# Performance work log

Measured on AMD Instinct MI355X. Metric: run time of the kernel, lower is better.

## Reference

```python
"""Hybrid decoder layer (Hymba-style parallel head groups) with adaLN conditioning.

One layer = macaron SwiGLU half-step -> parallel token mixing (differential-attention
head group || multi-head-latent-attention head group, one combined input projection,
concatenated outputs, one output projection) -> macaron SwiGLU half-step -> final RMSNorm.
Every sub-layer: pre-RMSNorm, adaLN shift/scale on its input, adaLN gate on its output.

Inputs:  x (BATCH, SEQ, D_MODEL) f32, c (BATCH, D_MODEL) f32, positions (BATCH, SEQ) int32,
         per-layer parameters stacked on a leading DEPTH axis, final_norm (D_MODEL,).
Output:  (BATCH, SEQ, D_MODEL).
"""
import math
import jax, jax.numpy as jnp
from jax import lax

D_MODEL = 1024
BATCH = 16
SEQ = 2048
DEPTH = 1

MIX_WIDTH = D_MODEL
DIFF_HEADS = 4
DIFF_HEAD_DIM = 64
DIFF_V_DIM = 2 * DIFF_HEAD_DIM
DIFF_WIDTH = DIFF_HEADS * DIFF_V_DIM
MLA_HEADS = 4
MLA_NOPE_DIM = 64
MLA_ROPE_DIM = 32
MLA_QK_DIM = MLA_NOPE_DIM + MLA_ROPE_DIM
MLA_V_DIM = (MIX_WIDTH - DIFF_WIDTH) // MLA_HEADS
MLA_WIDTH = MLA_HEADS * MLA_V_DIM
MLA_Q_RANK = 384
MLA_KV_RANK = 256
DIFF_QK_COLS = DIFF_HEADS * 2 * DIFF_HEAD_DIM
DIFF_V_COLS = DIFF_WIDTH
IN_SPLITS = (DIFF_QK_COLS,
             2 * DIFF_QK_COLS,
             2 * DIFF_QK_COLS + DIFF_V_COLS,
             2 * DIFF_QK_COLS + DIFF_V_COLS + MLA_Q_RANK,
             2 * DIFF_QK_COLS + DIFF_V_COLS + MLA_Q_RANK + MLA_KV_RANK)
IN_COLS = 2 * DIFF_QK_COLS + DIFF_V_COLS + MLA_Q_RANK + MLA_KV_RANK + MLA_ROPE_DIM
D_FF = 2816
ROPE_THETA = 10000.0
NORM_EPS = 1e-6
Q_BLOCK = 128
N_MOD = 9


def lambda_init_fn(layer_idx):
    return 0.8 - 0.6 * math.exp(-0.3 * layer_idx)


def rmsnorm(x, g):
    x32 = x.astype(jnp.float32)
    y = x32 * lax.rsqrt(jnp.mean(x32 * x32, axis=-1, keepdims=True) + NORM_EPS)
    return y.astype(x.dtype) * g


def modulate(xn, shift, scale):
    return xn * (1 + scale) + shift


def swiglu(x, w_gate, w_up, w_down):
    return (jax.nn.silu(x @ w_gate) * (x @ w_up)) @ w_down


def rope_tables(positions, dim):
    inv_freq = ROPE_THETA ** (-jnp.arange(0, dim, 2, dtype=jnp.float32) / dim)
    ang = positions.astype(jnp.float32)[..., None] * inv_freq
    return jnp.cos(ang), jnp.sin(ang)


def apply_rope(x, cos, sin):
    shape = cos.shape[:2] + (1,) * (x.ndim - 3) + cos.shape[-1:]
    cos = cos.reshape(shape).astype(x.dtype)
    sin = sin.reshape(shape).astype(x.dtype)
    x1, x2 = jnp.split(x, 2, axis=-1)
    return jnp.concatenate([x1 * cos - x2 * sin, x2 * cos + x1 * sin], axis=-1)


def causal_block_attention(q, k, v, scale, combine):
    """q, k: (B, S, H, M, Dk) with M softmax maps per head; v: (B, S, H, Dv).
    combine maps probabilities (B, H, M, Qb, Kb) -> value weights (B, H, Qb, Kb).
    Sweeps 128-query blocks; block i only reads keys [0, (i+1)*128)."""
    S = q.shape[1]
    outs = []
    for i in range(S // Q_BLOCK):
        q0 = i * Q_BLOCK
        kend = q0 + Q_BLOCK
        qb = q[:, q0:kend]
        kb = k[:, :kend]
        vb = v[:, :kend]
        s = jnp.einsum('bqhmd,bkhmd->bhmqk', qb, kb,
                       preferred_element_type=jnp.float32) * scale
        causal = (q0 + jnp.arange(Q_BLOCK))[:, None] >= jnp.arange(kend)[None, :]
        s = jnp.where(causal, s, jnp.finfo(jnp.float32).min)
        p = jax.nn.softmax(s, axis=-1)
        w = combine(p).astype(v.dtype)
        outs.append(jnp.einsum('bhqk,bkhd->bqhd', w, vb))
    return jnp.concatenate(outs, axis=1)


def hybrid_mixer(h, cos_d, sin_d, cos_r, sin_r, layer_idx,
                 w_in, lq1, lk1, lq2, lk2, diff_subln,
                 mla_q_norm, mla_w_uq, mla_kv_norm, mla_w_ukv, mla_out_norm, w_out):
    B, S, _ = h.shape
    proj = h @ w_in
    dq, dk, dv, cq, ckv, kr = jnp.split(proj, IN_SPLITS, axis=-1)

    dq = apply_rope(dq.reshape(B, S, DIFF_HEADS, 2, DIFF_HEAD_DIM), cos_d, sin_d)
    dk = apply_rope(dk.reshape(B, S, DIFF_HEADS, 2, DIFF_HEAD_DIM), cos_d, sin_d)
    dv = dv.reshape(B, S, DIFF_HEADS, DIFF_V_DIM)
    lam_init = lambda_init_fn(layer_idx)
    f32 = jnp.float32
    lam = (jnp.exp(jnp.sum(lq1.astype(f32) * lk1.astype(f32)))
           - jnp.exp(jnp.sum(lq2.astype(f32) * lk2.astype(f32))) + lam_init)
    od = causal_block_attention(dq, dk, dv, DIFF_HEAD_DIM ** -0.5,
                                lambda p: p[:, :, 0] - lam * p[:, :, 1])
    od = rmsnorm(od, diff_subln) * (1 - lam_init)
    od = od.reshape(B, S, DIFF_WIDTH)

    cq = rmsnorm(cq, mla_q_norm)
    q = (cq @ mla_w_uq).reshape(B, S, MLA_HEADS, MLA_QK_DIM)
    q_nope, q_rope = jnp.split(q, [MLA_NOPE_DIM], axis=-1)
    q_rope = apply_rope(q_rope, cos_r, sin_r)
    ckv = rmsnorm(ckv, mla_kv_norm)
    kv = (ckv @ mla_w_ukv).reshape(B, S, MLA_HEADS, MLA_NOPE_DIM + MLA_V_DIM)
    k_nope, mv = jnp.split(kv, [MLA_NOPE_DIM], axis=-1)
    kr = apply_rope(kr, cos_r, sin_r)
    kr = jnp.broadcast_to(kr[:, :, None, :], (B, S, MLA_HEADS, MLA_ROPE_DIM))
    qm = jnp.concatenate([q_nope, q_rope], axis=-1)[:, :, :, None, :]
    km = jnp.concatenate([k_nope, kr], axis=-1)[:, :, :, None, :]
    om = causal_block_attention(qm, km, mv, MLA_QK_DIM ** -0.5, lambda p: p[:, :, 0])
    om = rmsnorm(om.reshape(B, S, MLA_WIDTH), mla_out_norm)

    return jnp.concatenate([od, om], axis=-1) @ w_out


def setup_inputs(seed: int = 0) -> dict:
    key = jax.random.key(seed)
    ks = iter(jax.random.split(key, 40))
    nrm = lambda shape, s: jax.random.normal(next(ks), shape, jnp.float32) * s
    gain = lambda shape: 1.0 + nrm(shape, 0.02)
    D, L = D_MODEL, DEPTH
    offs = jax.random.randint(next(ks), (BATCH, 1), 0, 1024, dtype=jnp.int32)
    positions = offs + jnp.arange(SEQ, dtype=jnp.int32)[None, :]
    return {
        "x": nrm((BATCH, SEQ, D), 1.0),
        "c": nrm((BATCH, D), 1.0),
        "positions": positions,
        "w_ada": nrm((L, D, N_MOD * D), D ** -0.5),
        "b_ada": nrm((L, N_MOD * D), 0.02),
        "ffn1_norm": gain((L, D)),
        "ffn1_w_gate": nrm((L, D, D_FF), D ** -0.5),
        "ffn1_w_up": nrm((L, D, D_FF), D ** -0.5),
        "ffn1_w_down": nrm((L, D_FF, D), D_FF ** -0.5),
        "mix_norm": gain((L, D)),
        "w_in": nrm((L, D, IN_COLS), D ** -0.5),
        "diff_lambda_q1": nrm((L, DIFF_HEAD_DIM), 0.1),
        "diff_lambda_k1": nrm((L, DIFF_HEAD_DIM), 0.1),
        "diff_lambda_q2": nrm((L, DIFF_HEAD_DIM), 0.1),
        "diff_lambda_k2": nrm((L, DIFF_HEAD_DIM), 0.1),
        "diff_subln": gain((L, DIFF_V_DIM)),
        "mla_q_norm": gain((L, MLA_Q_RANK)),
        "mla_w_uq": nrm((L, MLA_Q_RANK, MLA_HEADS * MLA_QK_DIM), MLA_Q_RANK ** -0.5),
        "mla_kv_norm": gain((L, MLA_KV_RANK)),
        "mla_w_ukv": nrm((L, MLA_KV_RANK, MLA_HEADS * (MLA_NOPE_DIM + MLA_V_DIM)), MLA_KV_RANK ** -0.5),
        "mla_out_norm": gain((L, MLA_WIDTH)),
        "w_out": nrm((L, MIX_WIDTH, D), MIX_WIDTH ** -0.5),
        "ffn2_norm": gain((L, D)),
        "ffn2_w_gate": nrm((L, D, D_FF), D ** -0.5),
        "ffn2_w_up": nrm((L, D, D_FF), D ** -0.5),
        "ffn2_w_down": nrm((L, D_FF, D), D_FF ** -0.5),
        "final_norm": gain((D,)),
    }


def reference(x, c, positions, w_ada, b_ada,
              ffn1_norm, ffn1_w_gate, ffn1_w_up, ffn1_w_down,
              mix_norm, w_in, diff_lambda_q1, diff_lambda_k1, diff_lambda_q2, diff_lambda_k2,
              diff_subln, mla_q_norm, mla_w_uq, mla_kv_norm, mla_w_ukv, mla_out_norm, w_out,
              ffn2_norm, ffn2_w_gate, ffn2_w_up, ffn2_w_down, final_norm):
    B, S, D = x.shape
    cos_d, sin_d = rope_tables(positions, DIFF_HEAD_DIM)
    cos_r, sin_r = rope_tables(positions, MLA_ROPE_DIM)
    c_act = jax.nn.silu(c)
    h = x
    for l in range(DEPTH):
        mod = (c_act @ w_ada[l] + b_ada[l]).reshape(B, N_MOD, D)[:, :, None, :]
        sh1, sc1, g1, sh2, sc2, g2, sh3, sc3, g3 = [mod[:, j] for j in range(N_MOD)]
        u = modulate(rmsnorm(h, ffn1_norm[l]), sh1, sc1)
        h = h + 0.5 * g1 * swiglu(u, ffn1_w_gate[l], ffn1_w_up[l], ffn1_w_down[l])
        u = modulate(rmsnorm(h, mix_norm[l]), sh2, sc2)
        h = h + g2 * hybrid_mixer(u, cos_d, sin_d, cos_r, sin_r, l,
                                  w_in[l], diff_lambda_q1[l], diff_lambda_k1[l],
                                  diff_lambda_q2[l], diff_lambda_k2[l], diff_subln[l],
                                  mla_q_norm[l], mla_w_uq[l], mla_kv_norm[l], mla_w_ukv[l],
                                  mla_out_norm[l], w_out[l])
        u = modulate(rmsnorm(h, ffn2_norm[l]), sh3, sc3)
        h = h + 0.5 * g3 * swiglu(u, ffn2_w_gate[l], ffn2_w_up[l], ffn2_w_down[l])
    return rmsnorm(h, final_norm)
```

## Files before the change

kernel.hip:

```cpp
#include <hip/hip_runtime.h>
#include <hip/hip_cooperative_groups.h>
#include <cstdio>
#include <cstdint>
namespace cg = cooperative_groups;
namespace pg8 {
#define PG8_LAS __attribute__((address_space(3)))
typedef unsigned short bf16_t;
typedef short bf16x8 __attribute__((ext_vector_type(8)));
typedef float f32x4 __attribute__((ext_vector_type(4)));
typedef unsigned u32x4 __attribute__((ext_vector_type(4)));
constexpr int BM = 256, BK = 64, HALF = 128, HTB = HALF * BK * 2  , STAGE_BYTES = 8 * HTB, NXCD = 8, WGM = 8;

__host__ __device__ __forceinline__ int lds_byte(int r, int c) { const int st = (r >> 4) * 2 + (c >> 5), rr = r & 15, cc = c & 31, ob = rr * 64 + cc * 2; return st * 1024 + (ob ^ (((ob >> 9) & 1) << 5)); }
__host__ __device__ __forceinline__ void stage_rc(int b, int& R, int& C) { const int st = b / 1024, sb = b % 1024, swz = sb ^ (((sb >> 9) & 1) << 5); R = (st >> 1) * 16 + swz / 64; C = (st & 1) * 32 + (swz % 64) / 2; }
__host__ __device__ __forceinline__ int perm32(int rho) { const int n = rho >> 4, i = rho & 15; return 8 * (i >> 2) + 4 * n + (i & 3); }

struct Unit { int pm, pn; };
struct Gemm { const bf16_t* A; const bf16_t* Bt; int M, N, K; };

struct StaticOrder {
    int nM, nN, nwg, G, c;
    __host__ __device__ void init(int M, int N, int G_, int c_) { nM = M / BM; nN = N / BM; nwg = nM * nN; G = G_; c = c_; }
    __host__ __device__ bool next(int i, Unit& u) const {
        const long L = (long)i * G + c; if (L >= nwg) return false;
// ... 132 lines not shown
#define REP_ATT 1
#endif
#ifndef REP_P2
#define REP_P2 1
#endif
#ifndef REP_P1
#define REP_P1 1
#endif
#ifndef REP_P3
#define REP_P3 1
#endif
#ifndef REP_P5
#define REP_P5 1
#endif
#ifndef REP_P0
#define REP_P0 1
#endif
#ifndef GEMM_SP2
#define GEMM_SP2 true
#endif
#ifndef REP_P6
#define REP_P6 1
#endif
#ifndef EXTRA_SYNC
#define EXTRA_SYNC 0
#endif
constexpr int BATCH = 16, SEQ = 2048, DM = 1024, M = BATCH * SEQ, DFF = 2816, NMOD = 9 * DM;
constexpr float NORM_EPS = 1e-6f;
constexpr float LOG2E = 1.4426950408889634f;
constexpr float QSC_DIFF = 0.125f * LOG2E;
constexpr float QSC_MLA = 0.10206207261596577f * LOG2E;

constexpr size_t MiB = 1u << 20;
constexpr size_t WS_CTL = 0, WS_LAM = 4096, WS_MODF = 1 * MiB, WS_COSD = 2 * MiB, WS_SIND = 6 * MiB, WS_COSR = 10 * MiB, WS_SINR = 12 * MiB;
constexpr size_t WS_SSCQ = 14 * MiB, WS_SSCKV = 15 * MiB, WS_SSOM = 15 * MiB + 512 * 1024;
constexpr size_t WS_WGU1 = 16 * MiB, WS_WD1 = 27 * MiB, WS_WGU2 = 33 * MiB, WS_WD2 = 44 * MiB, WS_WIN = 50 * MiB, WS_WOUT = 55 * MiB, WS_WUQ = 57 * MiB, WS_WUKV = 58 * MiB;
constexpr size_t WS_U = 64 * MiB, WS_HID = 128 * MiB;
constexpr size_t WS_DQ = 128 * MiB, WS_DK = 160 * MiB, WS_DV = 192 * MiB, WS_CQ = 224 * MiB, WS_CKV = 248 * MiB, WS_KR = 264 * MiB, WS_MQ = 266 * MiB, WS_MK = 290 * MiB, WS_MV = 306 * MiB;
constexpr size_t WS_CV1 = 61 * MiB, WS_CV2 = 62 * MiB, WS_U3 = 338 * MiB, WS_HB = 402 * MiB, WS_END = 466 * MiB, WS_XBUF = 59 * MiB, WS_PCNT = 65536;
static_assert(WS_HID + (size_t)M * DFF * 2 <= WS_END && WS_MV + (size_t)M * 512 * 2 <= WS_END, "ws map");


__device__ __forceinline__ int lane_id() { int l; asm volatile("v_mbcnt_lo_u32_b32 %0, -1, 0\n\tv_mbcnt_hi_u32_b32 %0, -1, %0" : "=v"(l)); return l; }
namespace pg8 {
typedef unsigned u32x2 __attribute__((ext_vector_type(2)));
__device__ __forceinline__ u32x4 pack8(const f32x4 a, const f32x4 b) { u32x4 w; w.x = cvt_pk_bf16(a[0], a[1]); w.y = cvt_pk_bf16(a[2], a[3]); w.z = cvt_pk_bf16(b[0], b[1]); w.w = cvt_pk_bf16(b[2], b[3]); return w; }
__device__ __forceinline__ u32x2 pack4(const f32x4 a) { u32x2 w; w.x = cvt_pk_bf16(a[0], a[1]); w.y = cvt_pk_bf16(a[2], a[3]); return w; }
__device__ __forceinline__ float silu_f(float g) { return g * __builtin_amdgcn_rcpf(1.f + __builtin_amdgcn_exp2f(-LOG2E * g)); }
__device__ __forceinline__ float sumsq4(const f32x4 a) { return (a[0] * a[0] + a[1] * a[1]) + (a[2] * a[2] + a[3] * a[3]); }

__device__ __forceinline__ void deferred_norm_fixup(f32x4 (&acc)[2][2][4][2], const Unit& u, int wr, int wc, int fr, int fq, const float* ssh, const float* cv, int ncols) {
    const int row0 = u.pm * BM + wr * 64 + fr;
    const float* cb = cv + (size_t)(u.pm >> 3) * ncols + u.pn * BM + wc * 32 + 8 * fq;
    f32x4 c[2][2], st[2][4];
#pragma unroll
    for (int bj = 0; bj < 2; ++bj)
#pragma unroll
        for (int n = 0; n < 2; ++n) c[bj][n] = *(const f32x4*)(cb + bj * HALF + n * 4);
#pragma unroll
    for (int ai = 0; ai < 2; ++ai)
#pragma unroll
        for (int m = 0; m < 4; ++m) st[ai][m] = *(const f32x4*)(ssh + (size_t)(row0 + ai * HALF + m * 16) * 4);
#pragma unroll
    for (int ai = 0; ai < 2; ++ai)
#pragma unroll
        for (int m = 0; m < 4; ++m) {
            const float r = __builtin_amdgcn_rsqf(((st[ai][m][0] + st[ai][m][1]) + (st[ai][m][2] + st[ai][m][3])) * (1.f / DM) + NORM_EPS);
#pragma unroll
            for (int bj = 0; bj < 2; ++bj)
#pragma unroll
                for (int n = 0; n < 2; ++n) acc[ai][bj][m][n] = acc[ai][bj][m][n] * r + c[bj][n];
        }
}
template <bool DEFER> struct EpiSwiGLU {
    static constexpr bool PERM = true, AFTER_DRAIN = false, MIDK = false;
    bf16_t* O; int ldc; const float* ssh; const float* cv;
    __device__ __forceinline__ void operator()(f32x4 (&acc)[2][2][4][2], const Unit& u, int wr, int wc, int fr, int fq) const {
        if (DEFER) deferred_norm_fixup(acc, u, wr, wc, fr, fq, ssh, cv, 2 * DFF);
        const int row0 = u.pm * BM + wr * 64 + fr, col0 = u.pn * HALF + wc * 32 + 8 * fq;
#pragma unroll
        for (int ai = 0; ai < 2; ++ai)
#pragma unroll
            for (int m = 0; m < 4; ++m) {
                bf16_t* rowp = O + (size_t)(row0 + ai * HALF + m * 16) * ldc + col0;
                f32x4 h0, h1;
#pragma unroll
                for (int i = 0; i < 4; ++i) { h0[i] = silu_f(acc[ai][0][m][0][i]) * acc[ai][1][m][0][i]; h1[i] = silu_f(acc[ai][0][m][1][i]) * acc[ai][1][m][1][i]; }
                *(u32x4*)rowp = pack8(h0, h1);
            }
    }
};
struct EpiResid {
    static constexpr bool PERM = false, AFTER_DRAIN = false, MIDK = false;
    const float* base; float* out; const float* gate;
    __device__ __forceinline__ void operator()(const f32x4 (&acc)[2][2][4][2], const Unit& u, int wr, int wc, int fr, int fq) const {
        const int row0 = u.pm * BM + wr * 64 + fr, col0 = u.pn * BM + wc * 32 + 4 * fq;
        const float* gv = gate + (size_t)(u.pm >> 3) * NMOD + col0;
        f32x4 g[2][2];
#pragma unroll
        for (int bj = 0; bj < 2; ++bj)
#pragma unroll
            for (int n = 0; n < 2; ++n) g[bj][n] = *(const f32x4*)(gv + bj * HALF + n * 16);
#pragma unroll
        for (int ai = 0; ai < 2; ++ai)
#pragma unroll
            for (int m = 0; m < 4; ++m) {
                const size_t off = (size_t)(row0 + ai * HALF + m * 16) * DM + col0;
#pragma unroll
                for (int bj = 0; bj < 2; ++bj)
#pragma unroll
                    for (int n = 0; n < 2; ++n) { const f32x4 b = *(const f32x4*)(base + off + bj * HALF + n * 16); *(f32x4*)(out + off + bj * HALF + n * 16) = b + g[bj][n] * acc[ai][bj][m][n]; }
            }
    }
};
template <int FINAL, int BASE_BF16, int OUT_BF16, bool MIDK_ = false> struct EpiResidNorm {
    static constexpr bool PERM = true, AFTER_DRAIN = false, MIDK = MIDK_;
    const void* base_; void* out_; const float* modf; int gslot, sslot; bf16_t* U; const float* fn; float* xbuf; unsigned* cnt; unsigned want; PG8_LAS unsigned char* ldsx; const float* ssq;
    __device__ __forceinline__ void midk(f32x4 (&acc)[2][2][4][2], const Unit& u, int wr, int fr) const {
#pragma unroll
        for (int ai = 0; ai < 2; ++ai)
#pragma unroll
            for (int m = 0; m < 4; ++m) { const f32x4 s4 = *(const f32x4*)(ssq + (size_t)(u.pm * BM + ai * HALF + wr * 64 + m * 16 + fr) * 4);
                const float r = __builtin_amdgcn_rsqf(((s4[0] + s4[1]) + (s4[2] + s4[3])) * (1.f / 512.f) + NORM_EPS);
#pragma unroll
// ... 246 lines not shown
struct PassArgs { const bf16_t* Q; int pq; const bf16_t* K1; int pk1; const bf16_t* K2; int pk2; const bf16_t* V; int pv; };

template <int DQK>
__device__ __forceinline__ void flash_pass(f32x16 (&o)[4], float& l_out, const PassArgs& a, int q0, LAS unsigned char* lds, int tid, int wid, int lane) {
    const int r32 = lane & 31, hi = lane >> 5;
    bf16x8 qr[DQK / 16];
    { const bf16_t* qp = a.Q + (size_t)(q0 + wid * 32 + r32) * a.pq + hi * 8;
#pragma unroll
      for (int d0 = 0; d0 < DQK / 16; ++d0) qr[d0] = *(const bf16x8*)(qp + d0 * 16); }
    const unsigned kgo0 = (unsigned)(lane * a.pk1 + wid * 8) * 2u, kgo1 = (unsigned)(lane * a.pk2 + (wid & 3) * 8) * 2u;
    const size_t kstep0 = (size_t)(64 * a.pk1) * 2, kstep1 = (size_t)(64 * a.pk2) * 2, vstep = (size_t)(64 * a.pv) * 2;
    unsigned vgo[2];
#pragma unroll
    for (int i = 0; i < 2; ++i) { const int p = wid + 8 * i; vgo[i] = (unsigned)((16 * (p & 3) + (lane >> 2)) * a.pv + (4 * (p >> 2) + (lane & 3)) * 8) * 2u; }
    const int NT = (q0 + 256) >> 6;
    const int wq_lo = q0 + wid * 32, qrow = wq_lo + r32;
    float m_ref = -1e30f, l_run = 0.f;
#pragma unroll
    for (int db = 0; db < 4; ++db)
#pragma unroll
        for (int r = 0; r < 16; ++r) o[db][r] = 0.f;
    const unsigned kfo = (unsigned)(hi * 1024 + r32 * 16);
    const unsigned vfo = (unsigned)((4 * hi + ((lane & 15) >> 2)) * 64 + ((lane >> 4) & 1) * 32 + (lane & 3) * 8);
#define ATT_GLDS(g, l) glds16((const void*)(g), (unsigned)__builtin_amdgcn_readfirstlane((int)(unsigned)(uintptr_t)(l)))
#define ATT_DMAK(t, b) do { ATT_GLDS((const char*)a.K1 + (size_t)(t) * kstep0 + kgo0, lds + KOFF + (b) * KBUF + wid * 1024); \
        if (DQK == 96 && wid < 4) ATT_GLDS((const char*)a.K2 + (size_t)(t) * kstep1 + kgo1, lds + KOFF + (b) * KBUF + (8 + wid) * 1024); } while (0)
#define ATT_DMAV(t, b) do { _Pragma("unroll") for (int i = 0; i < 2; ++i) ATT_GLDS((const char*)a.V + (size_t)(t) * vstep + vgo[i], lds + VOFF + (b) * VBUF + (wid + 8 * i) * 1024); } while (0)
#define ATT_SYNC() do { asm volatile("s_waitcnt vmcnt(0)" ::: "memory"); __syncthreads(); } while (0)
#define ATT_SB() __builtin_amdgcn_sched_barrier(0)
#define ATT_KRD(dst, kb_, d0) do { dst[0] = *(const LAS bf16x8*)(kb_ + (d0) * 2048); dst[1] = *(const LAS bf16x8*)(kb_ + (d0) * 2048 + 512); } while (0)
#define ATT_KMM(P0, P1, src, d0) do { \
        if ((d0) == 0) { P0 = __builtin_amdgcn_mfma_f32_32x32x16_bf16(src[0], qr[d0], zero16, 0, 0, 0); P1 = __builtin_amdgcn_mfma_f32_32x32x16_bf16(src[1], qr[d0], zero16, 0, 0, 0); } \
        else { P0 = __builtin_amdgcn_mfma_f32_32x32x16_bf16(src[0], qr[d0], P0, 0, 0, 0); P1 = __builtin_amdgcn_mfma_f32_32x32x16_bf16(src[1], qr[d0], P1, 0, 0, 0); } } while (0)
#define ATT_QK(P0, P1, b) do { const LAS unsigned char* kb_ = lds + KOFF + (b) * KBUF + kfo; bf16x8 ka_[2], kc_[2]; \
        ATT_KRD(ka_, kb_, 0); ATT_SB(); ATT_KRD(kc_, kb_, 1); ATT_SB(); ATT_KMM(P0, P1, ka_, 0); ATT_SB(); \
        ATT_KRD(ka_, kb_, 2); ATT_SB(); ATT_KMM(P0, P1, kc_, 1); ATT_SB(); \
        ATT_KRD(kc_, kb_, 3); ATT_SB(); ATT_KMM(P0, P1, ka_, 2); ATT_SB(); \
        if (DQK == 96) { ATT_KRD(ka_, kb_, 4); ATT_SB(); } \
        ATT_KMM(P0, P1, kc_, 3); ATT_SB(); \
        if (DQK == 96) { ATT_KRD(kc_, kb_, 5); ATT_SB(); ATT_KMM(P0, P1, ka_, 4); ATT_SB(); ATT_KMM(P0, P1, kc_, 5); ATT_SB(); } } while (0)
#define ATT_VRD(dst, vb_, j) do { _Pragma("unroll") for (int s_ = 0; s_ < 2; ++s_) { dst[2 * s_] = vtr(vb_ + (((j) >> 1) * 4 + 2 * ((j) & 1) + s_) * 1024); dst[2 * s_ + 1] = vtr(vb_ + (((j) >> 1) * 4 + 2 * ((j) & 1) + s_) * 1024 + 512); } } while (0)
#define ATT_VMM(PW, src, j) do { _Pragma("unroll") for (int s_ = 0; s_ < 2; ++s_) { \
        const bf16x8 vf_ = (bf16x8){src[2 * s_][0], src[2 * s_][1], src[2 * s_][2], src[2 * s_][3], src[2 * s_ + 1][0], src[2 * s_ + 1][1], src[2 * s_ + 1][2], src[2 * s_ + 1][3]}; \
        o[(j) >> 1] = __builtin_amdgcn_mfma_f32_32x32x16_bf16(vf_, __builtin_bit_cast(bf16x8, PW[2 * ((j) & 1) + s_]), o[(j) >> 1], 0, 0, 0); } } while (0)
#define ATT_PV(PW, b) do { const LAS unsigned char* vb_ = lds + VOFF + (b) * VBUF + vfo; s16x4 va_[4], vc_[4]; \
        ATT_VRD(va_, vb_, 0); ATT_SB(); \
        ATT_VRD(vc_, vb_, 1); ATT_SB(); ATT_VMM(PW, va_, 0); ATT_SB(); ATT_VRD(va_, vb_, 2); ATT_SB(); ATT_VMM(PW, vc_, 1); ATT_SB(); \
        ATT_VRD(vc_, vb_, 3); ATT_SB(); ATT_VMM(PW, va_, 2); ATT_SB(); ATT_VRD(va_, vb_, 4); ATT_SB(); ATT_VMM(PW, vc_, 3); ATT_SB(); \
        ATT_VRD(vc_, vb_, 5); ATT_SB(); ATT_VMM(PW, va_, 4); ATT_SB(); ATT_VRD(va_, vb_, 6); ATT_SB(); ATT_VMM(PW, vc_, 5); ATT_SB(); \
        ATT_VRD(vc_, vb_, 7); ATT_SB(); ATT_VMM(PW, va_, 6); ATT_SB(); ATT_VMM(PW, vc_, 7); ATT_SB(); } while (0)
#define ATT_SOFTMAX(t, P0, P1, PW) do { \
        if (64 * (t) + 63 > wq_lo) { const int kb0_ = 64 * (t) + 4 * hi; \
            _Pragma("unroll") for (int r = 0; r < 16; ++r) { const int kv_ = kb0_ + (r & 3) + 8 * (r >> 2); if (kv_ > qrow) P0[r] = -1e30f; if (kv_ + 32 > qrow) P1[r] = -1e30f; } } \
        float mxa_ = __builtin_fmaxf(__builtin_fmaxf(P0[0], P0[1]), P1[0]), mxb_ = __builtin_fmaxf(__builtin_fmaxf(P0[2], P0[3]), P1[1]); mxa_ = __builtin_fmaxf(__builtin_fmaxf(mxa_, P1[2]), P1[3]); \
        _Pragma("unroll") for (int r = 4; r < 16; r += 4) { mxa_ = __builtin_fmaxf(__builtin_fmaxf(mxa_, P0[r]), P0[r + 1]); mxb_ = __builtin_fmaxf(__builtin_fmaxf(mxb_, P0[r + 2]), P0[r + 3]); \
                                                             mxa_ = __builtin_fmaxf(__builtin_fmaxf(mxa_, P1[r]), P1[r + 1]); mxb_ = __builtin_fmaxf(__builtin_fmaxf(mxb_, P1[r + 2]), P1[r + 3]); } \
        float mx_ = __builtin_fmaxf(mxa_, mxb_); \
        { auto rr_ = __builtin_amdgcn_permlane32_swap(__float_as_uint(mx_), __float_as_uint(mx_), false, false); mx_ = __builtin_fmaxf(__uint_as_float(rr_[0]), __uint_as_float(rr_[1])); }     \
        if (__any(mx_ > m_ref + 8.f)) { const float mn_ = fmaxf(m_ref, mx_), al_ = __builtin_amdgcn_exp2f(m_ref - mn_); m_ref = mn_; l_run *= al_; \
            _Pragma("unroll") for (int db = 0; db < 4; ++db) _Pragma("unroll") for (int r = 0; r < 16; ++r) o[db][r] *= al_; } \
        float rs_ = 0.f; \
        _Pragma("unroll") for (int r = 0; r < 16; ++r) { P0[r] = __builtin_amdgcn_exp2f(P0[r] - m_ref); P1[r] = __builtin_amdgcn_exp2f(P1[r] - m_ref); rs_ += P0[r] + P1[r]; } \
        l_run += rs_; \
        _Pragma("unroll") for (int j = 0; j < 4; ++j) { PW[0][j] = cvtpk(P0[2 * j], P0[2 * j + 1]); PW[1][j] = cvtpk(P0[8 + 2 * j], P0[9 + 2 * j]); PW[2][j] = cvtpk(P1[2 * j], P1[2 * j + 1]); PW[3][j] = cvtpk(P1[8 + 2 * j], P1[9 + 2 * j]); } } while (0)
#define ATT_NEED(t) (64 * (t) <= wq_lo + 31)
#define ATT_MXC(P0, P1, j) do { mxa_ = __builtin_fmaxf(__builtin_fmaxf(mxa_, P0[2 * (j)]), P0[2 * (j) + 1]); mxb_ = __builtin_fmaxf(__builtin_fmaxf(mxb_, P1[2 * (j)]), P1[2 * (j) + 1]); } while (0)
#define ATT_EXC(P0, P1, PW, c) do { _Pragma("unroll") for (int r = 4 * (c); r < 4 * (c) + 4; ++r) { P0[r] = __builtin_amdgcn_exp2f(P0[r] - m_ref); P1[r] = __builtin_amdgcn_exp2f(P1[r] - m_ref); rs_ += P0[r] + P1[r]; } \
        PW[(c) >> 1][2 * ((c) & 1)] = cvtpk(P0[4 * (c)], P0[4 * (c) + 1]); PW[(c) >> 1][2 * ((c) & 1) + 1] = cvtpk(P0[4 * (c) + 2], P0[4 * (c) + 3]); \
        PW[2 + ((c) >> 1)][2 * ((c) & 1)] = cvtpk(P1[4 * (c)], P1[4 * (c) + 1]); PW[2 + ((c) >> 1)][2 * ((c) & 1) + 1] = cvtpk(P1[4 * (c) + 2], P1[4 * (c) + 3]); } while (0)
#define ATT_FAST(SE0, SE1, SO0, SO1, PAR) do { \
        { const LAS unsigned char* vb_ = lds + VOFF + (1 - (PAR)) * VBUF + vfo; s16x4 va_[4], vc_[4]; float mxa_ = -3.0e38f, mxb_ = -3.0e38f; \
          ATT_VRD(va_, vb_, 0); ATT_SB(); \
          ATT_VRD(vc_, vb_, 1); ATT_SB(); ATT_VMM(pwa, va_, 0); ATT_MXC(SE0, SE1, 0); ATT_SB(); ATT_VRD(va_, vb_, 2); ATT_SB(); ATT_VMM(pwa, vc_, 1); ATT_MXC(SE0, SE1, 1); ATT_SB(); \
          ATT_VRD(vc_, vb_, 3); ATT_SB(); ATT_VMM(pwa, va_, 2); ATT_MXC(SE0, SE1, 2); ATT_SB(); ATT_VRD(va_, vb_, 4); ATT_SB(); ATT_VMM(pwa, vc_, 3); ATT_MXC(SE0, SE1, 3); ATT_SB(); \
          ATT_VRD(vc_, vb_, 5); ATT_SB(); ATT_VMM(pwa, va_, 4); ATT_MXC(SE0, SE1, 4); ATT_SB(); ATT_VRD(va_, vb_, 6); ATT_SB(); ATT_VMM(pwa, vc_, 5); ATT_MXC(SE0, SE1, 5); ATT_SB(); \
          ATT_VRD(vc_, vb_, 7); ATT_SB(); ATT_VMM(pwa, va_, 6); ATT_MXC(SE0, SE1, 6); ATT_SB(); ATT_VMM(pwa, vc_, 7); ATT_MXC(SE0, SE1, 7); ATT_SB(); \
          float mx_ = __builtin_fmaxf(mxa_, mxb_); \
          { auto rr_ = __builtin_amdgcn_permlane32_swap(__float_as_uint(mx_), __float_as_uint(mx_), false, false); mx_ = __builtin_fmaxf(__uint_as_float(rr_[0]), __uint_as_float(rr_[1])); } \
          if (__any(mx_ > m_ref + 8.f)) { const float mn_ = fmaxf(m_ref, mx_), al_ = __builtin_amdgcn_exp2f(m_ref - mn_); m_ref = mn_; l_run *= al_; \
              _Pragma("unroll") for (int db = 0; db < 4; ++db) _Pragma("unroll") for (int r = 0; r < 16; ++r) o[db][r] *= al_; } } \
        { const LAS unsigned char* kb_ = lds + KOFF + (1 - (PAR)) * KBUF + kfo; bf16x8 ka_[2], kc_[2]; float rs_ = 0.f; \
          ATT_KRD(ka_, kb_, 0); ATT_SB(); ATT_KRD(kc_, kb_, 1); ATT_SB(); ATT_KMM(SO0, SO1, ka_, 0); ATT_EXC(SE0, SE1, pwa, 0); ATT_SB(); \
          ATT_KRD(ka_, kb_, 2); ATT_SB(); ATT_KMM(SO0, SO1, kc_, 1); ATT_EXC(SE0, SE1, pwa, 1); ATT_SB(); \
          ATT_KRD(kc_, kb_, 3); ATT_SB(); ATT_KMM(SO0, SO1, ka_, 2); ATT_EXC(SE0, SE1, pwa, 2); ATT_SB(); \
          if (DQK == 96) { ATT_KRD(ka_, kb_, 4); ATT_SB(); } \
          ATT_KMM(SO0, SO1, kc_, 3); ATT_EXC(SE0, SE1, pwa, 3); ATT_SB(); \
          if (DQK == 96) { ATT_KRD(kc_, kb_, 5); ATT_SB(); ATT_KMM(SO0, SO1, ka_, 4); ATT_SB(); ATT_KMM(SO0, SO1, kc_, 5); ATT_SB(); } \
          l_run += rs_; } } while (0)
#define ATT_IVAL(GRP, t, PAR, SE0, SE1, SO0, SO1) do { \
        if ((t) < NT) { if ((t) + 2 < NT) ATT_DMAK((t) + 2, PAR); ATT_DMAV(t, PAR); } \
        if (GRP == 0) { \
            if ((t) + 1 < NT && ATT_NEED((t) + 1)) ATT_QK(SO0, SO1, 1 - (PAR)); \
            if ((t) >= 1 && ATT_NEED((t) - 1)) ATT_PV(pwa, 1 - (PAR)); \
            if ((t) < NT && ATT_NEED(t)) ATT_SOFTMAX(t, SE0, SE1, pwa); \
        } else { \
            if ((t) >= 1 && ATT_NEED((t) - 1)) { ATT_SOFTMAX((t) - 1, SO0, SO1, pwa); ATT_PV(pwa, 1 - (PAR)); } \
            if ((t) + 1 < NT && ATT_NEED((t) + 1)) ATT_QK(SO0, SO1, 1 - (PAR)); \
        } \
        ATT_SYNC(); } while (0)
    f32x16 sa0, sa1, sb0, sb1; u32x4 pwa[4]; f32x16 zero16;
#pragma unroll
    for (int r = 0; r < 16; ++r) zero16[r] = 0.f;
#pragma unroll
    for (int j = 0; j < 4; ++j) pwa[j] = (u32x4){0u, 0u, 0u, 0u};
#ifdef T_GRP
    const int grp = T_GRP;
#else
    const int grp = wid >> 2;
#endif
    ATT_DMAK(0, 0); ATT_DMAK(1, 1); ATT_SYNC();
    ATT_QK(sa0, sa1, 0);
// ... 35 lines not shown

constexpr int LDS_BYTES = 147456, MISC_OFF = 131072 + 8192;
typedef unsigned short bf16_t;
typedef float f32x4 __attribute__((ext_vector_type(4)));
typedef unsigned u32x4 __attribute__((ext_vector_type(4)));
typedef unsigned u32x2 __attribute__((ext_vector_type(2)));

struct Args { const void* in[27]; float* out; unsigned char* ws; unsigned long long use_cg; };

__device__ __forceinline__ float wave_sum(float v) {
#pragma unroll
    for (int o = 1; o < 64; o <<= 1) v += __shfl_xor(v, o);
    return v;
}
__device__ __forceinline__ unsigned f2bf(float f) { unsigned u = __builtin_bit_cast(unsigned, f); return (u + 0x7fffu + ((u >> 16) & 1u)) >> 16; }
__device__ __forceinline__ unsigned pk2(float lo, float hi) { return f2bf(lo) | (f2bf(hi) << 16); }

enum { WK_GU = 0, WK_PLAIN = 1, WK_IN = 2, WK_UQ = 3, WK_UKV = 4, WK_OUT = 5 };
template <int KIND>
__device__ __forceinline__ void transpose_item(const float* W, const float* W2, const float* ks1, const float* ks2, int K, int Nsrc, int Ndst, bf16_t* WT, LAS float* scr, int item, int lane) {
    const int nblk = Ndst / 32, kb = item / nblk, nb = item % nblk, k0 = 64 * kb, n0 = 32 * nb;
    const int np = n0 + (lane & 31);
    const float* src = W; int sc = np; bool valid = true;
    if (KIND == WK_GU) { const int tile = np >> 8, p = np & 255; src = (p >> 7) ? W2 : W; sc = tile * 128 + (p & 127); }
    else if (KIND == WK_IN) { const int tile = np >> 8, p = np & 255, bj = p >> 7, wc = (p & 127) >> 5, j = p & 31;
        if (tile < 4) sc = 256 * tile + 64 * wc + 32 * bj + j;
        else if (tile < 6) sc = 256 * tile + p;
        else if (tile == 6) sc = 1536 + p;
        else if (tile == 7) { if (bj == 0) sc = 1792 + p; else if (wc == 0) sc = 2176 + 16 * ((j >> 2) & 1) + 4 * (j >> 3) + (j & 3); else valid = false; }
        else sc = 1920 + p; }
    else if (KIND == WK_UQ) { const int tile = np >> 8, p = np & 255, bj = p >> 7, wc = (p & 127) >> 5, j = p & 31;
        if (bj == 0) sc = (2 * tile + (wc >> 1)) * 96 + 32 * (wc & 1) + j;
        else if (wc < 2) sc = (2 * tile + wc) * 96 + 64 + 16 * ((j >> 2) & 1) + 4 * (j >> 3) + (j & 3);
        else valid = false; }
    else if (KIND == WK_UKV) { if (np < 256) sc = (np >> 6) * 192 + (np & 63); else { const int q = np - 256; sc = (q >> 7) * 192 + 64 + (q & 127); } }
    float vv[32];
#pragma unroll
    for (int i = 0; i < 32; ++i) { const int k = k0 + 2 * i + (lane >> 5); const int ksrc = (KIND == WK_OUT) ? ((k + 512) & 1023) : k; vv[i] = valid ? src[(size_t)ksrc * Nsrc + sc] : 0.f; }
#pragma unroll
    for (int i = 0; i < 32; ++i) { const int kk = 2 * i + (lane >> 5), k = k0 + kk; float v = vv[i];
        if (KIND == WK_UQ || KIND == WK_UKV) v *= ks1[k];
        if (KIND == WK_OUT) v *= (k < 512) ? ks2[k] : ks1[(k - 512) & 127] * 0.8f;
        scr[kk * 33 + (lane & 31)] = v; }
    asm volatile("s_waitcnt lgkmcnt(0)" ::: "memory");
    const int c = lane & 7;
#pragma unroll
    for (int j = 0; j < 4; ++j) { const int n = (lane >> 3) + 8 * j; const LAS float* s = scr + (8 * c) * 33 + n;
        u32x4 o; o.x = pk2(s[0 * 33], s[1 * 33]); o.y = pk2(s[2 * 33], s[3 * 33]); o.z = pk2(s[4 * 33], s[5 * 33]); o.w = pk2(s[6 * 33], s[7 * 33]);
        *(u32x4*)(WT + (size_t)(n0 + n) * K + k0 + 8 * c) = o; }
    asm volatile("s_waitcnt lgkmcnt(0)" ::: "memory");
}

__device__ __forceinline__ void norm_mod_pass(const float* h, bf16_t* u, const float* modf, int slot_sh, int gw, int NGW, int lane, int nrows) {
    for (int row = gw; row < nrows; row += 2 * NGW) {
        const int row2 = row + NGW; const bool has2 = row2 < nrows;
        const f32x4* hr0 = (const f32x4*)(h + (size_t)row * DM) + lane; const f32x4* hr1 = (const f32x4*)(h + (size_t)(has2 ? row2 : row) * DM) + lane;
        f32x4 v0[4], v1[4]; float s0 = 0.f, s1 = 0.f;
#pragma unroll
        for (int j = 0; j < 4; ++j) { v0[j] = hr0[64 * j]; v1[j] = hr1[64 * j]; }
#pragma unroll
        for (int j = 0; j < 4; ++j) { s0 += (v0[j][0] * v0[j][0] + v0[j][1] * v0[j][1]) + (v0[j][2] * v0[j][2] + v0[j][3] * v0[j][3]); s1 += (v1[j][0] * v1[j][0] + v1[j][1] * v1[j][1]) + (v1[j][2] * v1[j][2] + v1[j][3] * v1[j][3]); }
        const float r0 = __builtin_amdgcn_rsqf(wave_sum(s0) * (1.f / DM) + NORM_EPS), r1 = __builtin_amdgcn_rsqf(wave_sum(s1) * (1.f / DM) + NORM_EPS);
#pragma unroll
        for (int q = 0; q < 2; ++q) { if (q == 1 && !has2) break;
            const int rw = q ? row2 : row; const int b = rw >> 11; const float rstd = q ? r1 : r0;
            const f32x4* ar = (const f32x4*)(modf + (size_t)b * NMOD + (slot_sh + 1) * DM) + lane;
            const f32x4* sr = (const f32x4*)(modf + (size_t)b * NMOD + slot_sh * DM) + lane;
            unsigned long long* o8 = (unsigned long long*)(u + (size_t)rw * DM) + lane;
#pragma unroll
            for (int j = 0; j < 4; ++j) { const f32x4 a = ar[64 * j], sh = sr[64 * j]; const f32x4 y = (q ? v1[j] : v0[j]) * rstd * a + sh;
                o8[64 * j] = (unsigned long long)pk2(y[0], y[1]) | ((unsigned long long)pk2(y[2], y[3]) << 32); } }
    }
}

#define XB_TMO      128
#define XB_XCNT(j)  (256  + 64 * (j))
#define XB_XSUB(j)  (1280 + 64 * (j))
#define XB_XGEN(j)  (2304 + 64 * (j))
#define XB_TOP      3328
#define XB_TOPGEN   3392
#define XCD_BAR_WORDS 3456
#define XB_SPIN_CAP (1u << 18)

__device__ __forceinline__ unsigned xb_ld(unsigned* p)              { return __hip_atomic_load(p, __ATOMIC_RELAXED, __HIP_MEMORY_SCOPE_AGENT); }
__device__ __forceinline__ unsigned xb_add(unsigned* p, unsigned v) { return __hip_atomic_fetch_add(p, v, __ATOMIC_RELAXED, __HIP_MEMORY_SCOPE_AGENT); }
__device__ __forceinline__ unsigned xb_xcc_id() { return (unsigned)__builtin_amdgcn_s_getreg((3 << 11) | 20) & 0xFu; }
#define XB_SPIN(cond, bar) do { unsigned _sp = 0; while (cond) { __builtin_amdgcn_s_sleep(1); \
    if ((++_sp & 255u) == 0u) { if (xb_ld(&(bar)[XB_TMO])) break; if (_sp > XB_SPIN_CAP) { atomicAdd(&(bar)[XB_TMO], 1u); break; } } } } while (0)

struct XcdBarrier {
    unsigned* bar; unsigned x; unsigned G;
    volatile LAS unsigned* st;
};

__device__ __forceinline__ XcdBarrier xcd_barrier_post(unsigned* bar, volatile LAS unsigned* st, const bool leader, const unsigned G) {
    XcdBarrier b; b.bar = bar; b.x = xb_xcc_id(); b.st = st; b.G = G;
    if (leader) (void)xb_add(&bar[XB_XCNT(b.x)], 1u);
    return b;
}
__device__ __forceinline__ void xcd_barrier_complete(unsigned* bar, unsigned x, const unsigned G, unsigned& nloc, unsigned& nx) {
    unsigned sum, cnt, mine, sp = 0u;
    for (;;) {
        sum = 0u; cnt = 0u; mine = 0u;
#pragma unroll
        for (unsigned j = 0; j < 16; ++j) { const unsigned c = xb_ld(&bar[XB_XCNT(j)]); sum += c; cnt += (c > 0u) ? 1u : 0u; mine = (j == x) ? c : mine; }
        if (sum == G) break;
        __builtin_amdgcn_s_sleep(1);
        if ((++sp & 255u) == 0u) { if (xb_ld(&bar[XB_TMO])) break; if (sp > XB_SPIN_CAP) { atomicAdd(&bar[XB_TMO], 1u); break; } }
    }
    nloc = mine > 0u ? mine : 1u; nx = cnt > 0u ? cnt : 1u;
}

__device__ __forceinline__ void xcd_barrier(const XcdBarrier& b, const bool leader) {
    asm volatile("s_waitcnt vmcnt(0)" ::: "memory");
    __syncthreads();
    if (leader) {
        unsigned* bar = b.bar;
        __builtin_amdgcn_s_waitcnt(0);
        unsigned nloc = b.st[0], nx = b.st[1];
        if (nloc == 0u) { xcd_barrier_complete(bar, b.x, b.G, nloc, nx); b.st[0] = nloc; b.st[1] = nx; }
        const unsigned old = xb_add(&bar[XB_XSUB(b.x)], 1u);
        const unsigned gen = old / nloc;
        if (old + 1u == (gen + 1u) * nloc) {
// ... 17 lines not shown

template <class Epi>
__device__ __forceinline__ void run_gemm(LAS unsigned char* lds, const bf16_t* A, const bf16_t* Bt, int N, int K, const Epi& E, const int tid) {
    pg8::Gemm g{A, Bt, M, N, K}; pg8::StaticOrder S; S.init(M, N, (int)gridDim.x, (int)blockIdx.x);
    pg8::gemm_phase<Epi, pg8::StaticOrder, true, GEMM_SP2>(lds, g, S, E, tid);
}

__global__ void __launch_bounds__(512) hymba_fwd(Args args) {
    extern __shared__ __attribute__((aligned(16))) unsigned char lds_raw[];
    LAS unsigned char* lds = (LAS unsigned char*)lds_raw;
    cg::grid_group grid = cg::this_grid();
    const int wid = __builtin_amdgcn_readfirstlane(threadIdx.x >> 6);
#define TID() ((wid << 6) | lane_id())
    const int G = gridDim.x, gw = blockIdx.x * 8 + wid, NGW = G * 8;
    { const int tid = TID(); volatile LAS unsigned* MISC0 = (volatile LAS unsigned*)(lds + MISC_OFF); if (tid < 32) MISC0[tid] = 0u; }
    unsigned char* ws = args.ws;
    volatile LAS unsigned* MISC = (volatile LAS unsigned*)(lds + MISC_OFF);
    __syncthreads();
    const int NISL = (G == 256) ? 8 : 1, isl = (int)blockIdx.x % NISL, GI = G / NISL, jblk = (int)blockIdx.x / NISL;
    const XcdBarrier xbar = xcd_barrier_post((unsigned*)(ws + WS_CTL) + 2048, MISC + 8, TID() == 0, (unsigned)G);
    const XcdBarrier ibar = xcd_barrier_post((unsigned*)(ws + WS_CTL) + 32768 + 4096 * isl, MISC + 10, TID() == 0, (unsigned)GI);
#define GSYNC_ALL() xcd_barrier(xbar, TID() == 0)
#define GSYNC() xcd_barrier(ibar, TID() == 0)
    const float* x = (const float*)args.in[0];
    float* out = args.out;
    float* modf = (float*)(ws + WS_MODF);
    float* COSD = (float*)(ws + WS_COSD); float* SIND = (float*)(ws + WS_SIND); float* COSR = (float*)(ws + WS_COSR); float* SINR = (float*)(ws + WS_SINR);
    float* SSCQ = (float*)(ws + WS_SSCQ); float* SSCKV = (float*)(ws + WS_SSCKV); float* SSOM = (float*)(ws + WS_SSOM);
    bf16_t* WGU1 = (bf16_t*)(ws + WS_WGU1); bf16_t* WD1 = (bf16_t*)(ws + WS_WD1); bf16_t* WGU2 = (bf16_t*)(ws + WS_WGU2); bf16_t* WD2 = (bf16_t*)(ws + WS_WD2);
    bf16_t* WIN = (bf16_t*)(ws + WS_WIN); bf16_t* WOUT = (bf16_t*)(ws + WS_WOUT); bf16_t* WUQ = (bf16_t*)(ws + WS_WUQ); bf16_t* WUKV = (bf16_t*)(ws + WS_WUKV);
    bf16_t* U = (bf16_t*)(ws + WS_U); bf16_t* HID = (bf16_t*)(ws + WS_HID);
    bf16_t* DQ = (bf16_t*)(ws + WS_DQ); bf16_t* DK = (bf16_t*)(ws + WS_DK); bf16_t* DV = (bf16_t*)(ws + WS_DV); bf16_t* CQ = (bf16_t*)(ws + WS_CQ); bf16_t* CKV = (bf16_t*)(ws + WS_CKV);
    bf16_t* KR = (bf16_t*)(ws + WS_KR); bf16_t* MQ = (bf16_t*)(ws + WS_MQ); bf16_t* MK = (bf16_t*)(ws + WS_MK); bf16_t* MV = (bf16_t*)(ws + WS_MV);
    bf16_t* ATT = U; bf16_t* U3 = (bf16_t*)(ws + WS_U3); bf16_t* HB = (bf16_t*)(ws + WS_HB);

    for (int rep0 = 0; rep0 < REP_P0; ++rep0) {
        const int tid = TID(), lane = tid & 63;
        if (REP_P0 > 1) __syncthreads();
        if (blockIdx.x < 144) {
            const float* c = (const float*)args.in[1]; const float* w_ada = (const float*)args.in[3]; const float* b_ada = (const float*)args.in[4];
            LAS float* cs = (LAS float*)lds; LAS float* red = (LAS float*)(lds + 65536);
            for (int i = tid; i < BATCH * DM; i += 512) { const float v = c[i]; cs[i] = v / (1.f + __expf(-v)); }
            __syncthreads();
            const int col = blockIdx.x * 64 + lane;
            float acc[16];
#pragma unroll
            for (int b = 0; b < 16; ++b) acc[b] = 0.f;
            const float* wp = w_ada + (size_t)(wid * 128) * NMOD + col;
            for (int k0 = 0; k0 < 128; k0 += 16) {
                float w[16];
#pragma unroll
                for (int j = 0; j < 16; ++j) w[j] = wp[(size_t)(k0 + j) * NMOD];
#pragma unroll
                for (int b = 0; b < 16; ++b) {
#pragma unroll
                    for (int q = 0; q < 4; ++q) { const f32x4 c4 = *(const LAS f32x4*)(cs + b * DM + wid * 128 + k0 + 4 * q);
                        acc[b] += (c4[0] * w[4 * q] + c4[1] * w[4 * q + 1]) + (c4[2] * w[4 * q + 2] + c4[3] * w[4 * q + 3]); } }
            }
#pragma unroll
            for (int b = 0; b < 16; ++b) red[(wid * 16 + b) * 64 + lane] = acc[b];
            __syncthreads();
            const int slot = (blockIdx.x * 64) >> 10;
            const float* gn = (slot == 1) ? (const float*)args.in[5] : (slot == 4) ? (const float*)args.in[9] : (const float*)args.in[22];
#pragma unroll
            for (int h = 0; h < 2; ++h) { const int b = (tid >> 6) + 8 * h; float s = 0.f;
#pragma unroll
                for (int w = 0; w < 8; ++w) s += red[(w * 16 + b) * 64 + lane];
                s += b_ada[col];
                if (slot == 1 || slot == 4 || slot == 7) s = gn[col & 1023] * (1.f + s);
                if (slot == 2 || slot == 8) s *= 0.5f;
                modf[(size_t)b * NMOD + col] = s; }
            __syncthreads();
        }
        if (blockIdx.x == 255 && tid == 0) {
            const float* q1 = (const float*)args.in[11]; const float* k1 = (const float*)args.in[12]; const float* q2 = (const float*)args.in[13]; const float* k2 = (const float*)args.in[14];
            float s1 = 0.f, s2 = 0.f;
            for (int i = 0; i < 64; ++i) { s1 += q1[i] * k1[i]; s2 += q2[i] * k2[i]; }
            *(float*)(ws + WS_LAM) = __expf(s1) - __expf(s2) + 0.2f;
        }
        { const int* pos = (const int*)args.in[2];
          const int gt = blockIdx.x * 512 + tid, NGT = G * 512;
          for (int i = gt; i < M * 32; i += NGT) { const int row = i >> 5, j = i & 31;
              const float inv = exp2f(-(float)(2 * j) * (13.287712379549449f / 64.f)); const float ang = (float)pos[row] * inv;
              const double rv = (double)ang * 0.15915494309189535; const float fr = (float)(rv - __builtin_rint(rv));
              COSD[i] = __builtin_amdgcn_cosf(fr); SIND[i] = __builtin_amdgcn_sinf(fr); }
          for (int i = gt; i < M * 16; i += NGT) { const int row = i >> 4, j = i & 15;
              const float inv = exp2f(-(float)(2 * j) * (13.287712379549449f / 32.f)); const float ang = (float)pos[row] * inv;
              const double rv = (double)ang * 0.15915494309189535; const float fr = (float)(rv - __builtin_rint(rv));
              COSR[i] = __builtin_amdgcn_cosf(fr); SINR[i] = __builtin_amdgcn_sinf(fr); } }
        { LAS float* scr = (LAS float*)(lds + wid * 16384);
          constexpr int I_GU = 16 * 176, I_D = 44 * 32, I_IN = 16 * 72, I_OUT = 16 * 32, I_UQ = 6 * 16, I_UKV = 4 * 24;
          constexpr int NITEMS = 2 * (I_GU + I_D) + I_IN + I_OUT + I_UQ + I_UKV;
          const int gwr = ((blockIdx.x + 112) & 255) * 8 + wid;
          for (int it = gwr; it < NITEMS; it += NGW) {
              int r = it;
              if (r < I_GU) { transpose_item<WK_GU>((const float*)args.in[6], (const float*)args.in[7], nullptr, nullptr, DM, DFF, 2 * DFF, WGU1, scr, r, lane); continue; } r -= I_GU;
              if (r < I_GU) { transpose_item<WK_GU>((const float*)args.in[23], (const float*)args.in[24], nullptr, nullptr, DM, DFF, 2 * DFF, WGU2, scr, r, lane); continue; } r -= I_GU;
              if (r < I_D) { transpose_item<WK_PLAIN>((const float*)args.in[8], nullptr, nullptr, nullptr, DFF, DM, DM, WD1, scr, r, lane); continue; } r -= I_D;
              if (r < I_D) { transpose_item<WK_PLAIN>((const float*)args.in[25], nullptr, nullptr, nullptr, DFF, DM, DM, WD2, scr, r, lane); continue; } r -= I_D;
              if (r < I_IN) { transpose_item<WK_IN>((const float*)args.in[10], nullptr, nullptr, nullptr, DM, 2208, 2304, WIN, scr, r, lane); continue; } r -= I_IN;
              if (r < I_OUT) { transpose_item<WK_OUT>((const float*)args.in[21], nullptr, (const float*)args.in[15], (const float*)args.in[20], DM, DM, DM, WOUT, scr, r, lane); continue; } r -= I_OUT;
              if (r < I_UQ) { transpose_item<WK_UQ>((const float*)args.in[17], nullptr, (const float*)args.in[16], nullptr, 384, 384, 512, WUQ, scr, r, lane); continue; } r -= I_UQ;
              transpose_item<WK_UKV>((const float*)args.in[19], nullptr, (const float*)args.in[18], nullptr, 256, 768, 768, WUKV, scr, r, lane);
          } }
    }
    if (args.use_cg) grid.sync(); else GSYNC_ALL();
    { const int rows_i = M / NISL; norm_mod_pass(x + (size_t)isl * rows_i * DM, U + (size_t)isl * rows_i * DM, modf + (size_t)(isl * (BATCH / NISL)) * NMOD, 0, jblk * 8 + wid, GI * 8, lane_id(), rows_i); }
    {
        const int lane = lane_id();
        float* CV1 = (float*)(ws + WS_CV1); float* CV2 = (float*)(ws + WS_CV2);
// ... 152 lines not shown
```

Before: 1.656 ms.

## Tweak norm fixup loads, softmax max reduction, norm pass batching, adaLN loop

```diff
diff --git a/kernel.hip b/kernel.hip
--- a/kernel.hip
+++ b/kernel.hip
@@ -208,7 +208,7 @@
 __device__ __forceinline__ void deferred_norm_fixup(f32x4 (&acc)[2][2][4][2], const Unit& u, int wr, int wc, int fr, int fq, const float* ssh, const float* cv, int ncols) {
     const int row0 = u.pm * BM + wr * 64 + fr;
     const float* cb = cv + (size_t)(u.pm >> 3) * ncols + u.pn * BM + wc * 32 + 8 * fq;
-    f32x4 c[2][2], st[2][4];
+    f32x4 c[2][2];
 #pragma unroll
     for (int bj = 0; bj < 2; ++bj)
 #pragma unroll
@@ -216,16 +216,14 @@
 #pragma unroll
     for (int ai = 0; ai < 2; ++ai)
 #pragma unroll
-        for (int m = 0; m < 4; ++m) st[ai][m] = *(const f32x4*)(ssh + (size_t)(row0 + ai * HALF + m * 16) * 4);
-#pragma unroll
-    for (int ai = 0; ai < 2; ++ai)
-#pragma unroll
         for (int m = 0; m < 4; ++m) {
-            const float r = __builtin_amdgcn_rsqf(((st[ai][m][0] + st[ai][m][1]) + (st[ai][m][2] + st[ai][m][3])) * (1.f / DM) + NORM_EPS);
+            const f32x4 st = *(const f32x4*)(ssh + (size_t)(row0 + ai * HALF + m * 16) * 4);
+            const float r = __builtin_amdgcn_rsqf(((st[0] + st[1]) + (st[2] + st[3])) * (1.f / DM) + NORM_EPS);
 #pragma unroll
             for (int bj = 0; bj < 2; ++bj)
 #pragma unroll
                 for (int n = 0; n < 2; ++n) acc[ai][bj][m][n] = acc[ai][bj][m][n] * r + c[bj][n];
+            if (m == 3) asm volatile("" ::: "memory");
         }
 }
 template <bool DEFER> struct EpiSwiGLU {
@@ -578,11 +576,9 @@
 #define ATT_SOFTMAX(t, P0, P1, PW) do { \
         if (64 * (t) + 63 > wq_lo) { const int kb0_ = 64 * (t) + 4 * hi; \
             _Pragma("unroll") for (int r = 0; r < 16; ++r) { const int kv_ = kb0_ + (r & 3) + 8 * (r >> 2); if (kv_ > qrow) P0[r] = -1e30f; if (kv_ + 32 > qrow) P1[r] = -1e30f; } } \
-        float mxa_ = __builtin_fmaxf(__builtin_fmaxf(P0[0], P0[1]), P1[0]), mxb_ = __builtin_fmaxf(__builtin_fmaxf(P0[2], P0[3]), P1[1]); mxa_ = __builtin_fmaxf(__builtin_fmaxf(mxa_, P1[2]), P1[3]); \
-        _Pragma("unroll") for (int r = 4; r < 16; r += 4) { mxa_ = __builtin_fmaxf(__builtin_fmaxf(mxa_, P0[r]), P0[r + 1]); mxb_ = __builtin_fmaxf(__builtin_fmaxf(mxb_, P0[r + 2]), P0[r + 3]); \
-                                                             mxa_ = __builtin_fmaxf(__builtin_fmaxf(mxa_, P1[r]), P1[r + 1]); mxb_ = __builtin_fmaxf(__builtin_fmaxf(mxb_, P1[r + 2]), P1[r + 3]); } \
-        float mx_ = __builtin_fmaxf(mxa_, mxb_); \
-        { auto rr_ = __builtin_amdgcn_permlane32_swap(__float_as_uint(mx_), __float_as_uint(mx_), false, false); mx_ = __builtin_fmaxf(__uint_as_float(rr_[0]), __uint_as_float(rr_[1])); }     \
+        float mx_ = fmaxf(P0[0], P1[0]); \
+        _Pragma("unroll") for (int r = 1; r < 16; ++r) mx_ = fmaxf(mx_, fmaxf(P0[r], P1[r])); \
+        mx_ = fmaxf(mx_, __shfl_xor(mx_, 32)); \
         if (__any(mx_ > m_ref + 8.f)) { const float mn_ = fmaxf(m_ref, mx_), al_ = __builtin_amdgcn_exp2f(m_ref - mn_); m_ref = mn_; l_run *= al_; \
             _Pragma("unroll") for (int db = 0; db < 4; ++db) _Pragma("unroll") for (int r = 0; r < 16; ++r) o[db][r] *= al_; } \
         float rs_ = 0.f; \
@@ -724,23 +720,26 @@
 }
 
 __device__ __forceinline__ void norm_mod_pass(const float* h, bf16_t* u, const float* modf, int slot_sh, int gw, int NGW, int lane, int nrows) {
-    for (int row = gw; row < nrows; row += 2 * NGW) {
-        const int row2 = row + NGW; const bool has2 = row2 < nrows;
-        const f32x4* hr0 = (const f32x4*)(h + (size_t)row * DM) + lane; const f32x4* hr1 = (const f32x4*)(h + (size_t)(has2 ? row2 : row) * DM) + lane;
-        f32x4 v0[4], v1[4]; float s0 = 0.f, s1 = 0.f;
-#pragma unroll
-        for (int j = 0; j < 4; ++j) { v0[j] = hr0[64 * j]; v1[j] = hr1[64 * j]; }
-#pragma unroll
-        for (int j = 0; j < 4; ++j) { s0 += (v0[j][0] * v0[j][0] + v0[j][1] * v0[j][1]) + (v0[j][2] * v0[j][2] + v0[j][3] * v0[j][3]); s1 += (v1[j][0] * v1[j][0] + v1[j][1] * v1[j][1]) + (v1[j][2] * v1[j][2] + v1[j][3] * v1[j][3]); }
-        const float r0 = __builtin_amdgcn_rsqf(wave_sum(s0) * (1.f / DM) + NORM_EPS), r1 = __builtin_amdgcn_rsqf(wave_sum(s1) * (1.f / DM) + NORM_EPS);
-#pragma unroll
-        for (int q = 0; q < 2; ++q) { if (q == 1 && !has2) break;
-            const int rw = q ? row2 : row; const int b = rw >> 11; const float rstd = q ? r1 : r0;
+    constexpr int R = 4;
+    for (int row = gw; row < nrows; row += R * NGW) {
+        f32x4 v[R][4]; float ss[R];
+#pragma unroll
+        for (int q = 0; q < R; ++q) { const int rw = (row + q * NGW < nrows) ? row + q * NGW : row; const f32x4* hr = (const f32x4*)(h + (size_t)rw * DM) + lane;
+#pragma unroll
+            for (int j = 0; j < 4; ++j) v[q][j] = hr[64 * j]; }
+#pragma unroll
+        for (int q = 0; q < R; ++q) { float s = 0.f;
+#pragma unroll
+            for (int j = 0; j < 4; ++j) s += (v[q][j][0] * v[q][j][0] + v[q][j][1] * v[q][j][1]) + (v[q][j][2] * v[q][j][2] + v[q][j][3] * v[q][j][3]);
+            ss[q] = __builtin_amdgcn_rsqf(wave_sum(s) * (1.f / DM) + NORM_EPS); }
+#pragma unroll
+        for (int q = 0; q < R; ++q) { const int rw = row + q * NGW; if (rw >= nrows) break;
+            const int b = rw >> 11; const float rstd = ss[q];
             const f32x4* ar = (const f32x4*)(modf + (size_t)b * NMOD + (slot_sh + 1) * DM) + lane;
             const f32x4* sr = (const f32x4*)(modf + (size_t)b * NMOD + slot_sh * DM) + lane;
             unsigned long long* o8 = (unsigned long long*)(u + (size_t)rw * DM) + lane;
 #pragma unroll
-            for (int j = 0; j < 4; ++j) { const f32x4 a = ar[64 * j], sh = sr[64 * j]; const f32x4 y = (q ? v1[j] : v0[j]) * rstd * a + sh;
+            for (int j = 0; j < 4; ++j) { const f32x4 a = ar[64 * j], sh = sr[64 * j]; const f32x4 y = v[q][j] * rstd * a + sh;
                 o8[64 * j] = (unsigned long long)pk2(y[0], y[1]) | ((unsigned long long)pk2(y[2], y[3]) << 32); } }
     }
 }
@@ -864,10 +863,9 @@
 #pragma unroll
                 for (int j = 0; j < 16; ++j) w[j] = wp[(size_t)(k0 + j) * NMOD];
 #pragma unroll
-                for (int b = 0; b < 16; ++b) {
-#pragma unroll
-                    for (int q = 0; q < 4; ++q) { const f32x4 c4 = *(const LAS f32x4*)(cs + b * DM + wid * 128 + k0 + 4 * q);
-                        acc[b] += (c4[0] * w[4 * q] + c4[1] * w[4 * q + 1]) + (c4[2] * w[4 * q + 2] + c4[3] * w[4 * q + 3]); } }
+                for (int j = 0; j < 16; ++j)
+#pragma unroll
+                    for (int b = 0; b < 16; ++b) acc[b] += cs[b * DM + wid * 128 + k0 + j] * w[j];
             }
 #pragma unroll
             for (int b = 0; b < 16; ++b) red[(wid * 16 + b) * 64 + lane] = acc[b];
```

New measurement: 1.644 ms. No clear change (-0.7%).
